# Performance work log

Hardware: AMD Instinct MI355X
Metric: run time of the kernel (lower is better)

## Reference

```python
"""Hybrid decoder residual block: parallel gated token mixers + squared-ReLU MLP, sandwich RMSNorm.

Per layer:
  h   = RMSNorm_pre_attn(x)
  one combined input projection of h -> [MLA q-latent | MLA kv-latent + rope key | diff q | diff k | diff v | gate logits]
  branch A: multi-head latent attention (low-rank q / kv compression, decoupled shared rotary key)
  branch B: differential attention (two causal softmax maps per head, weighted difference, learned lambda, per-head RMSNorm)
  each branch projected to D_MODEL, merged by per-channel sigmoid gates from h, then one output projection
  x   = x + RMSNorm_post_attn(y)
  x   = x + RMSNorm_post_mlp(relu(RMSNorm_pre_mlp(x) W_up)^2 W_down)

Inputs: x (BATCH, SEQ, D_MODEL) float32 and per-layer weights stacked on a leading DEPTH axis.
Output: (BATCH, SEQ, D_MODEL).
"""
import math
import jax, jax.numpy as jnp
from jax import lax

D_MODEL = 1024
BATCH = 8
SEQ = 2048
DEPTH = 1

N_MLA_HEADS = 8
D_MLA_NOPE = 64
D_MLA_ROPE = 32
D_MLA_V = 64
Q_LORA = 256
KV_LORA = 128
N_DIFF_HEADS = 8
D_DIFF_HEAD = 64
D_FF = 4 * D_MODEL
ROPE_THETA = 10000.0
Q_BLOCK = 128
EPS = 1e-6

C_QA = Q_LORA
C_KVA = KV_LORA + D_MLA_ROPE
C_DQ = 2 * N_DIFF_HEADS * D_DIFF_HEAD
C_DK = 2 * N_DIFF_HEADS * D_DIFF_HEAD
C_DV = N_DIFF_HEADS * 2 * D_DIFF_HEAD
C_GATE = 2 * D_MODEL
D_IN_TOTAL = C_QA + C_KVA + C_DQ + C_DK + C_DV + C_GATE
D_MLA_OUT = N_MLA_HEADS * D_MLA_V
D_DIFF_OUT = N_DIFF_HEADS * 2 * D_DIFF_HEAD


def rmsnorm(x, g):
    xf = x.astype(jnp.float32)
    y = xf * lax.rsqrt(jnp.mean(xf * xf, axis=-1, keepdims=True) + EPS)
    return (y * g.astype(jnp.float32)).astype(x.dtype)


def rope(x, pos):
    d = x.shape[-1]
    inv_freq = 1.0 / (ROPE_THETA ** (jnp.arange(0, d, 2, dtype=jnp.float32) / d))
    ang = pos[:, None] * inv_freq[None, :]
    cos = jnp.cos(ang)[None, :, None, :]
    sin = jnp.sin(ang)[None, :, None, :]
    xf = x.astype(jnp.float32)
    x1, x2 = xf[..., : d // 2], xf[..., d // 2:]
    out = jnp.concatenate([x1 * cos - x2 * sin, x2 * cos + x1 * sin], axis=-1)
    return out.astype(x.dtype)


def causal_softmax(q_blk, k_pre, q_start, scale):
    s = jnp.einsum('bqhd,bkhd->bhqk', q_blk, k_pre, preferred_element_type=jnp.float32) * scale
    nq, nk = q_blk.shape[1], k_pre.shape[1]
    mask = (q_start + jnp.arange(nq))[:, None] >= jnp.arange(nk)[None, :]
    s = jnp.where(mask[None, None], s, -jnp.inf)
    return jax.nn.softmax(s, axis=-1)


def block_causal_attention(q, k, v, scale, mix_probs):
    S = q.shape[1]
    outs = []
    for start in range(0, S, Q_BLOCK):
        end = start + Q_BLOCK
        p = causal_softmax(q[:, start:end], k[:, :end], start, scale)
        w = mix_probs(p).astype(v.dtype)
        outs.append(jnp.einsum('bhqk,bkhd->bqhd', w, v[:, :end]))
    return jnp.concatenate(outs, axis=1)


def setup_inputs(seed: int = 0) -> dict:
    key = jax.random.key(seed)
    ks = jax.random.split(key, 24)

    def dense(k, fan_in, fan_out):
        return jax.random.normal(k, (DEPTH, fan_in, fan_out), jnp.float32) * fan_in ** -0.5

    def gain(k, d):
        return 1.0 + 0.01 * jax.random.normal(k, (DEPTH, d), jnp.float32)

    return {
        "x": jax.random.normal(ks[0], (BATCH, SEQ, D_MODEL), jnp.float32),
        "pre_attn_g": gain(ks[1], D_MODEL),
        "w_in": dense(ks[2], D_MODEL, D_IN_TOTAL),
        "q_norm_g": gain(ks[3], Q_LORA),
        "w_q_b": dense(ks[4], Q_LORA, N_MLA_HEADS * (D_MLA_NOPE + D_MLA_ROPE)),
        "kv_norm_g": gain(ks[5], KV_LORA),
        "w_kv_b": dense(ks[6], KV_LORA, N_MLA_HEADS * (D_MLA_NOPE + D_MLA_V)),
        "lambda_q1": 0.1 * jax.random.normal(ks[7], (DEPTH, D_DIFF_HEAD), jnp.float32),
        "lambda_k1": 0.1 * jax.random.normal(ks[8], (DEPTH, D_DIFF_HEAD), jnp.float32),
        "lambda_q2": 0.1 * jax.random.normal(ks[9], (DEPTH, D_DIFF_HEAD), jnp.float32),
        "lambda_k2": 0.1 * jax.random.normal(ks[10], (DEPTH, D_DIFF_HEAD), jnp.float32),
        "subln_g": gain(ks[11], 2 * D_DIFF_HEAD),
        "w_br_mla": dense(ks[12], D_MLA_OUT, D_MODEL),
        "w_br_diff": dense(ks[13], D_DIFF_OUT, D_MODEL),
        "w_out": dense(ks[14], D_MODEL, D_MODEL),
        "post_attn_g": gain(ks[15], D_MODEL),
        "pre_mlp_g": gain(ks[16], D_MODEL),
        "w_mlp_up": dense(ks[17], D_MODEL, D_FF),
        "w_mlp_down": dense(ks[18], D_FF, D_MODEL),
        "post_mlp_g": gain(ks[19], D_MODEL),
    }


def reference(x, pre_attn_g, w_in, q_norm_g, w_q_b, kv_norm_g, w_kv_b,
              lambda_q1, lambda_k1, lambda_q2, lambda_k2, subln_g,
              w_br_mla, w_br_diff, w_out, post_attn_g, pre_mlp_g,
              w_mlp_up, w_mlp_down, post_mlp_g):
    B, S, _ = x.shape
    pos = jnp.arange(S, dtype=jnp.float32)
    splits = [C_QA, C_QA + C_KVA, C_QA + C_KVA + C_DQ, C_QA + C_KVA + C_DQ + C_DK,
              C_QA + C_KVA + C_DQ + C_DK + C_DV]
    mla_scale = 1.0 / math.sqrt(D_MLA_NOPE + D_MLA_ROPE)
    diff_scale = 1.0 / math.sqrt(D_DIFF_HEAD)

    for l in range(DEPTH):
        h = rmsnorm(x, pre_attn_g[l])
        proj = jnp.einsum('bsd,de->bse', h, w_in[l])
        qa, kva, dq, dk, dv, gate_logits = jnp.split(proj, splits, axis=-1)

        q = jnp.einsum('bsr,re->bse', rmsnorm(qa, q_norm_g[l]), w_q_b[l])
        q = q.reshape(B, S, N_MLA_HEADS, D_MLA_NOPE + D_MLA_ROPE)
        q_mla = jnp.concatenate([q[..., :D_MLA_NOPE], rope(q[..., D_MLA_NOPE:], pos)], axis=-1)
        c_kv, k_rope = kva[..., :KV_LORA], kva[..., KV_LORA:]
        k_rope = rope(k_rope[:, :, None, :], pos)
        kv = jnp.einsum('bsr,re->bse', rmsnorm(c_kv, kv_norm_g[l]), w_kv_b[l])
        kv = kv.reshape(B, S, N_MLA_HEADS, D_MLA_NOPE + D_MLA_V)
        k_nope, v_mla = kv[..., :D_MLA_NOPE], kv[..., D_MLA_NOPE:]
        k_mla = jnp.concatenate(
            [k_nope, jnp.broadcast_to(k_rope, (B, S, N_MLA_HEADS, D_MLA_ROPE))], axis=-1)
        o_mla = block_causal_attention(q_mla, k_mla, v_mla, mla_scale, lambda p: p)
        u_mla = jnp.einsum('bse,ed->bsd', o_mla.reshape(B, S, D_MLA_OUT), w_br_mla[l])

        lam_init = 0.8 - 0.6 * math.exp(-0.3 * l)
        lam = (jnp.exp(jnp.sum(lambda_q1[l].astype(jnp.float32) * lambda_k1[l].astype(jnp.float32)))
               - jnp.exp(jnp.sum(lambda_q2[l].astype(jnp.float32) * lambda_k2[l].astype(jnp.float32)))
               + lam_init)
        q_d = rope(dq.reshape(B, S, 2 * N_DIFF_HEADS, D_DIFF_HEAD), pos)
        k_d = rope(dk.reshape(B, S, 2 * N_DIFF_HEADS, D_DIFF_HEAD), pos)
        v_d = dv.reshape(B, S, N_DIFF_HEADS, 2 * D_DIFF_HEAD)

        def diff_mix(p):
            p = p.reshape(B, N_DIFF_HEADS, 2, p.shape[2], p.shape[3])
            return p[:, :, 0] - lam * p[:, :, 1]

        o_d = block_causal_attention(q_d, k_d, v_d, diff_scale, diff_mix)
        o_d = rmsnorm(o_d, subln_g[l]) * (1.0 - lam_init)
        u_diff = jnp.einsum('bse,ed->bsd', o_d.reshape(B, S, D_DIFF_OUT), w_br_diff[l])

        g_mla, g_diff = jnp.split(gate_logits, 2, axis=-1)
        mixed = jax.nn.sigmoid(g_mla) * u_mla + jax.nn.sigmoid(g_diff) * u_diff
        y = jnp.einsum('bsd,de->bse', mixed, w_out[l])
        x = x + rmsnorm(y, post_attn_g[l])

        h = rmsnorm(x, pre_mlp_g[l])
        m = jnp.square(jax.nn.relu(jnp.einsum('bsd,df->bsf', h, w_mlp_up[l])))
        m = jnp.einsum('bsf,fd->bsd', m, w_mlp_down[l])
        x = x + rmsnorm(m, post_mlp_g[l])
    return x
```

## Files before the change

kernel.hip:

```cpp
#include <hip/hip_runtime.h>
#include <hip/hip_cooperative_groups.h>
#include <cstdio>
#include <cstdint>
namespace cg = cooperative_groups;
#define MK_N_LAUNCHES 1
namespace pg8 {
#define PG8_LAS __attribute__((address_space(3)))
typedef unsigned short bf16_t;
typedef short bf16x8 __attribute__((ext_vector_type(8)));
typedef float f32x4 __attribute__((ext_vector_type(4)));
typedef unsigned u32x4 __attribute__((ext_vector_type(4)));
constexpr int BM = 256, BK = 64, HALF = 128, HTB = HALF * BK * 2  , STAGE_BYTES = 8 * HTB, NXCD = 8, WGM = 8;

__host__ __device__ __forceinline__ int lds_byte(int r, int c) { const int st = (r >> 4) * 2 + (c >> 5), rr = r & 15, cc = c & 31, ob = rr * 64 + cc * 2; return st * 1024 + (ob ^ (((ob >> 9) & 1) << 5)); }
__host__ __device__ __forceinline__ void stage_rc(int b, int& R, int& C) { const int st = b / 1024, sb = b % 1024, swz = sb ^ (((sb >> 9) & 1) << 5); R = (st >> 1) * 16 + swz / 64; C = (st & 1) * 32 + (swz % 64) / 2; }
__host__ __device__ __forceinline__ int perm32(int rho) { const int n = rho >> 4, i = rho & 15; return 8 * (i >> 2) + 4 * n + (i & 3); }

struct Unit { int pm, pn; };
struct Gemm { const bf16_t* A; const bf16_t* Bt; int M, N, K; };

struct StaticOrder {
    int nM, nN, nwg, G, c;
    __host__ __device__ void init(int M, int N, int G_, int c_) { nM = M / BM; nN = N / BM; nwg = nM * nN; G = G_; c = c_; }
    __host__ __device__ bool next(int i, Unit& u) const {
// ... 61 lines not shown
        PG8_WAIT_V(6); PG8_BAR;
    }
    for (;;) {
        const bool has_next = S.next(ui + 1, nxt);
        const char* nA = has_next ? (const char*)g.A + (size_t)nxt.pm * tstep : cA; const char* nB = has_next ? (const char*)g.Bt + (size_t)nxt.pn * tstep : cB;
        for (int t = 0; t < nt; t += 2) {
            const bool last = (t == nt - 2);
            const char* a1 = cA + (size_t)(t + 1) * kstep;
            const char* a2 = last ? nA : cA + (size_t)(t + 2) * kstep; const char* b2 = last ? nB : cB + (size_t)(t + 2) * kstep;
            const char* a3 = a2 + kstep; const char* b3 = b2 + kstep;
            if (last && has_next) S.a_ready(nxt);
            if constexpr (SP2) {
            PG8_LDB(B0, 0, 0); PG8_LDB(B1, 0, 1); PG8_SCHED; PG8_LDA(At, 0, 0); PG8_STAGE(PG8_SA(1, 1), a1 + hstep, voffA);
            PG8_WAIT_V(8); PG8_WAIT_L(0); PG8_BAR; PG8_MMA(0, 0, At, B0); PG8_MMA(0, 1, At, B1); PG8_BAR; PG8_SCHED;
            PG8_LDA(At, 0, 1); PG8_STAGE(PG8_SB(0, 0), b2, voffB); PG8_STAGE(PG8_SB(0, 1), b2 + hstep, voffB); PG8_STAGE(PG8_SA(0, 0), a2, voffA);
            PG8_WAIT_V(8); PG8_WAIT_L(0); PG8_BAR; PG8_MMA(1, 0, At, B0); PG8_MMA(1, 1, At, B1); PG8_BAR; PG8_SCHED;
            PG8_LDB(B0, 1, 0); PG8_LDB(B1, 1, 1); PG8_SCHED; PG8_LDA(At, 1, 0); PG8_STAGE(PG8_SA(0, 1), a2 + hstep, voffA);
            PG8_WAIT_V(8); PG8_WAIT_L(0); PG8_BAR; PG8_MMA(0, 0, At, B0); PG8_MMA(0, 1, At, B1); PG8_BAR; PG8_SCHED;
            PG8_LDA(At, 1, 1); PG8_STAGE(PG8_SB(1, 0), b3, voffB); PG8_STAGE(PG8_SB(1, 1), b3 + hstep, voffB); PG8_STAGE(PG8_SA(1, 0), a3, voffA);
            PG8_WAIT_V(8); PG8_WAIT_L(0); PG8_BAR; PG8_MMA(1, 0, At, B0); PG8_MMA(1, 1, At, B1); PG8_BAR; PG8_SCHED;
            } else {
            PG8_LDB(B0, 0, 0); PG8_SCHED; PG8_LDA(At, 0, 0); PG8_STAGE(PG8_SA(1, 1), a1 + hstep, voffA);
            PG8_WAIT_L(8); PG8_BAR; PG8_WAIT_L(0); PG8_MMA(0, 0, At, B0); PG8_BAR; PG8_SCHED;
            PG8_LDB(B1, 0, 1); PG8_STAGE(PG8_SB(0, 0), b2, voffB);
            PG8_BAR; PG8_WAIT_L(0); PG8_MMA(0, 1, At, B1); PG8_BAR;
            PG8_LDA(At, 0, 1); PG8_STAGE(PG8_SA(0, 0), a2, voffA);
            PG8_BAR; PG8_WAIT_L(0); PG8_MMA(1, 0, At, B0); PG8_BAR; PG8_SCHED;
            PG8_STAGE(PG8_SB(0, 1), b2 + hstep, voffB);
            PG8_WAIT_V(6); PG8_BAR; PG8_MMA(1, 1, At, B1); PG8_BAR;
            PG8_LDB(B0, 1, 0); PG8_SCHED; PG8_LDA(At, 1, 0); PG8_STAGE(PG8_SA(0, 1), a2 + hstep, voffA);
            PG8_WAIT_L(8); PG8_BAR; PG8_WAIT_L(0); PG8_MMA(0, 0, At, B0); PG8_BAR; PG8_SCHED;
            PG8_LDB(B1, 1, 1); PG8_STAGE(PG8_SB(1, 0), b3, voffB);
            PG8_BAR; PG8_WAIT_L(0); PG8_MMA(0, 1, At, B1); PG8_BAR;
            PG8_LDA(At, 1, 1); PG8_STAGE(PG8_SA(1, 0), a3, voffA);
            PG8_BAR; PG8_WAIT_L(0); PG8_MMA(1, 0, At, B0); PG8_BAR; PG8_SCHED;
            PG8_STAGE(PG8_SB(1, 1), b3 + hstep, voffB);
            PG8_WAIT_V(6); PG8_BAR; PG8_MMA(1, 1, At, B1); PG8_BAR;
            }
        }
        if constexpr (ALIGN_EPI) { if (wr == 0) PG8_BAR; }
        if constexpr (!Epi::AFTER_DRAIN) { E(acc, cur, wr, wc, fr, fq); S.done(cur); }
        if (!has_next) break;
#pragma unroll
        for (int a = 0; a < 2; ++a)
#pragma unroll
            for (int b = 0; b < 2; ++b)
#pragma unroll
                for (int m = 0; m < 4; ++m)
#pragma unroll
                    for (int n = 0; n < 2; ++n) acc[a][b][m][n] = (f32x4){0.f, 0.f, 0.f, 0.f};
        cur = nxt; cA = nA; cB = nB; ++ui;
        if constexpr (ALIGN_EPI) { if (wr == 1) PG8_BAR; }
    }
    PG8_WAIT_V(0);
    if constexpr (!ALIGN_EPI) { if (wr == 0) PG8_BAR; }
    PG8_BAR;
    if constexpr (Epi::AFTER_DRAIN) { E.fused(acc, cur, wr, wc, fr, fq, lds, wid, lane); S.done(cur); }
#undef PG8_SA
#undef PG8_SB
#undef PG8_STAGE
#undef PG8_LDA
#undef PG8_LDB
#undef PG8_MMA
#undef PG8_WAIT_V
#undef PG8_WAIT_L
#undef PG8_BAR
#undef PG8_SCHED
}
}

#ifndef MK_N_LAUNCHES
#define MK_N_LAUNCHES 1
#endif
#define DI __device__ __forceinline__
#define LAS __attribute__((address_space(3)))
constexpr int BATCH = 8, SEQ = 2048, DM = 1024, M = BATCH * SEQ, FF = 4096;
constexpr int NPROJ = 5632;
constexpr float EPS = 1e-6f, LOG2E = 1.4426950408889634f;
constexpr float QS_MLA = 0.10206207261596575f * LOG2E, QS_DIFF = 0.125f * LOG2E;
constexpr size_t MiB = 1u << 20;
constexpr size_t WS_WIN = 2 * MiB, WS_WUP = 13 * MiB, WS_WDOWN = 21 * MiB, WS_WBRD = 29 * MiB, WS_WOUT = 31 * MiB, WS_WBRM = 33 * MiB, WS_WQB = 34 * MiB, WS_WKVB = 34 * MiB + 512 * 1024;
constexpr size_t WS_QD = 36 * MiB, WS_KD = 68 * MiB, WS_VD = 100 * MiB, WS_QM = 132 * MiB, WS_KM = 156 * MiB, WS_VM = 180 * MiB, WS_QA = 196 * MiB, WS_CKV = 204 * MiB, WS_XN = 208 * MiB;
constexpr size_t WS_OM = WS_XN, WS_MIX = WS_KD, WS_T = WS_QM, WS_Y = WS_QM, WS_H = 36 * MiB, WS_MO = 164 * MiB, WS_CTL = 240 * MiB;
constexpr size_t CT_SSQ = 0, CT_SSKV = 256 * 1024, CT_SSY = 512 * 1024, CT_SSM = 1536 * 1024, CT_RD = 2560 * 1024, CT_RM = 3072 * 1024;
constexpr int LDS_BYTES = 147456;
constexpr int NPH = 10;

using pg8::f32x4; using pg8::u32x4; using pg8::bf16_t; using pg8::Unit;
typedef float f32x2_t __attribute__((ext_vector_type(2))); typedef __bf16 bf16x2_t __attribute__((ext_vector_type(2)));
DI unsigned cvt_pk_bf16(float lo, float hi) { const f32x2_t v = {lo, hi}; const bf16x2_t b = __builtin_convertvector(v, bf16x2_t); return __builtin_bit_cast(unsigned, b); }
typedef unsigned u32x2 __attribute__((ext_vector_type(2)));

DI u32x4 pack8(f32x4 a, f32x4 b) { u32x4 w; w.x = cvt_pk_bf16(a[0], a[1]); w.y = cvt_pk_bf16(a[2], a[3]); w.z = cvt_pk_bf16(b[0], b[1]); w.w = cvt_pk_bf16(b[2], b[3]); return w; }
DI u32x2 pack4(f32x4 a) { u32x2 w; w.x = cvt_pk_bf16(a[0], a[1]); w.y = cvt_pk_bf16(a[2], a[3]); return w; }
DI float bf_lo(unsigned w) { return __uint_as_float(w << 16); }
DI float bf_hi(unsigned w) { return __uint_as_float(w & 0xffff0000u); }
DI float sumsq4(f32x4 a) { return (a[0] * a[0] + a[1] * a[1]) + (a[2] * a[2] + a[3] * a[3]); }
DI float wave_sum(float v) {
#pragma unroll
    for (int o = 1; o < 64; o <<= 1) v += __shfl_xor(v, o);
    return v;
}
DI void rope4(f32x4& a, f32x4& b, const float* tab) {
    const f32x4 t0 = *(const f32x4*)tab, t1 = *(const f32x4*)(tab + 4);
    const f32x4 c = {t0[0], t0[2], t1[0], t1[2]}, s = {t0[1], t0[3], t1[1], t1[3]};
    const f32x4 lo = a * c - b * s, hi = b * c + a * s; a = lo; b = hi;
}
DI f32x4 sig4(f32x4 v) { f32x4 o;
#pragma unroll
    for (int e = 0; e < 4; ++e) o[e] = __builtin_amdgcn_rcpf(1.0f + __builtin_amdgcn_exp2f(-v[e] * LOG2E));
    return o; }

#define ACC_ARG const f32x4 (&acc)[2][2][4][2]
#define FOR_AM _Pragma("unroll") for (int ai = 0; ai < 2; ++ai) _Pragma("unroll") for (int m = 0; m < 4; ++m)
struct EpiProj {
    static constexpr bool PERM = true, AFTER_DRAIN = false;
    bf16_t *QA, *CKV, *KM, *QD, *KD, *VD, *G; float *ssq, *sskv; const float *RD, *RM;
    DI void operator()(ACC_ARG, const Unit& u, int wr, int wc, int fr, int fq) const {
        asm volatile("" : "+v"(fr), "+v"(fq));
        const int pn = u.pn, rb = u.pm * 256 + wr * 64 + fr, cw = wc * 32 + fq * 8;
        if (pn == 0) {
            FOR_AM { const int row = rb + ai * 128 + m * 16; float s = 0.f;
#pragma unroll
                for (int bj = 0; bj < 2; ++bj) { const f32x4 v0 = acc[ai][bj][m][0], v1 = acc[ai][bj][m][1]; s += sumsq4(v0) + sumsq4(v1);
                    *(u32x4*)(QA + (size_t)row * 256 + bj * 128 + cw) = pack8(v0, v1); }
                s += __shfl_xor(s, 16); s += __shfl_xor(s, 32); if (fq == 0) ssq[row * 4 + wc] = s; }
        } else if (pn == 1) {
            FOR_AM { const int row = rb + ai * 128 + m * 16; const f32x4 v0 = acc[ai][0][m][0], v1 = acc[ai][0][m][1];
                float s = sumsq4(v0) + sumsq4(v1);
                *(u32x4*)(CKV + (size_t)row * 128 + cw) = pack8(v0, v1);
                s += __shfl_xor(s, 16); s += __shfl_xor(s, 32); if (fq == 0) sskv[row * 4 + wc] = s;
                if (wc == 0) { f32x4 a = acc[ai][1][m][0], b = acc[ai][1][m][1]; const int pos = row & (SEQ - 1);
                    rope4(a, b, RM + (pos * 16 + 4 * fq) * 2); const u32x2 lo = pack4(a), hi = pack4(b);
#pragma unroll
                    for (int h = 0; h < 8; ++h) { bf16_t* kp = KM + (size_t)row * 768 + h * 96 + 64 + 4 * fq; *(u32x2*)kp = lo; *(u32x2*)(kp + 16) = hi; } } }
        } else if (pn < 10) {
            const bool isq = pn < 6; bf16_t* dst = isq ? QD : KD; const int ct = (isq ? pn - 2 : pn - 6) * 256; const float sc = isq ? QS_DIFF : 1.f;
            const int g = 4 * (wc & 1) + fq;
            FOR_AM { const int row = rb + ai * 128 + m * 16, pos = row & (SEQ - 1);
#pragma unroll
                for (int bj = 0; bj < 2; ++bj) { f32x4 a = acc[ai][bj][m][0], b = acc[ai][bj][m][1]; rope4(a, b, RD + (pos * 32 + 4 * g) * 2); a = a * sc; b = b * sc;
                    bf16_t* p = dst + (size_t)row * 1024 + ct + (2 * bj + (wc >> 1)) * 64 + 4 * g; *(u32x2*)p = pack4(a); *(u32x2*)(p + 32) = pack4(b); } }
        } else if (pn < 14) {
            FOR_AM { const int row = rb + ai * 128 + m * 16;
#pragma unroll
                for (int bj = 0; bj < 2; ++bj) *(u32x4*)(VD + (size_t)row * 1024 + (pn - 10) * 256 + bj * 128 + cw) = pack8(acc[ai][bj][m][0], acc[ai][bj][m][1]); }
        } else {
            FOR_AM { const int row = rb + ai * 128 + m * 16;
#pragma unroll
                for (int bj = 0; bj < 2; ++bj) *(u32x4*)(G + (size_t)row * 2048 + (pn - 14) * 256 + bj * 128 + cw) = pack8(sig4(acc[ai][bj][m][0]), sig4(acc[ai][bj][m][1])); }
        }
    }
};
struct EpiQ {
    static constexpr bool PERM = true, AFTER_DRAIN = false;
    const float* ssq; bf16_t* QM; const float* RM;
    DI void operator()(ACC_ARG, const Unit& u, int wr, int wc, int fr, int fq) const {
        asm volatile("" : "+v"(fr), "+v"(fq));
        const int pn = u.pn, rb = u.pm * 256 + wr * 64 + fr, cw = wc * 32 + fq * 8;
        FOR_AM { const int row = rb + ai * 128 + m * 16; const f32x4 s4 = *(const f32x4*)(ssq + row * 4);
            const float rs = rsqrtf(((s4[0] + s4[1]) + (s4[2] + s4[3])) * (1.f / 256.f) + EPS) * QS_MLA;
            if (pn < 2) {
#pragma unroll
                for (int bj = 0; bj < 2; ++bj) { const int c = pn * 256 + bj * 128 + cw;
                    *(u32x4*)(QM + (size_t)row * 768 + (c >> 6) * 96 + (c & 63)) = pack8(acc[ai][bj][m][0] * rs, acc[ai][bj][m][1] * rs); }
            } else { const int pos = row & (SEQ - 1);
#pragma unroll
// ... 47 lines not shown
    }
};
struct EpiF32SS {
    static constexpr bool PERM = true, AFTER_DRAIN = false;
    float* O; float* ss;
    DI void operator()(ACC_ARG, const Unit& u, int wr, int wc, int fr, int fq) const {
        asm volatile("" : "+v"(fr), "+v"(fq));
        const int rb = u.pm * 256 + wr * 64 + fr, cb = u.pn * 256 + wc * 32 + fq * 8;
        FOR_AM { const int row = rb + ai * 128 + m * 16; float s = 0.f;
#pragma unroll
            for (int bj = 0; bj < 2; ++bj) { const f32x4 v0 = acc[ai][bj][m][0], v1 = acc[ai][bj][m][1]; s += sumsq4(v0) + sumsq4(v1);
                float* op = O + (size_t)row * 1024 + cb + bj * 128; *(f32x4*)op = v0; *(f32x4*)(op + 4) = v1; }
            s += __shfl_xor(s, 16); s += __shfl_xor(s, 32); if (fq == 0) ss[row * 16 + u.pn * 4 + wc] = s; }
    }
};
struct EpiUp {
    static constexpr bool PERM = true, AFTER_DRAIN = false;
    bf16_t* H;
    DI void operator()(ACC_ARG, const Unit& u, int wr, int wc, int fr, int fq) const {
        asm volatile("" : "+v"(fr), "+v"(fq));
        const int rb = u.pm * 256 + wr * 64 + fr, cb = u.pn * 256 + wc * 32 + fq * 8;
        FOR_AM { const int row = rb + ai * 128 + m * 16;
#pragma unroll
            for (int bj = 0; bj < 2; ++bj) { f32x4 v0 = acc[ai][bj][m][0], v1 = acc[ai][bj][m][1];
#pragma unroll
                for (int e = 0; e < 4; ++e) { const float a = fmaxf(v0[e], 0.f), b = fmaxf(v1[e], 0.f); v0[e] = a * a; v1[e] = b * b; }
                *(u32x4*)(H + (size_t)row * FF + cb + bj * 128) = pack8(v0, v1); } }
    }
};

template <int MODE> DI int src_col(int c) {
    if (MODE == 0) return c;
    if (MODE == 1) {
        if (c < 256) return c;
        if (c < 512) { int p = c - 256; if (p < 128) return 256 + p; p -= 128; if (p >= 32) return -1; return 384 + 16 * ((p >> 2) & 1) + 4 * (p >> 3) + (p & 3); }
        if (c < 2560) { const int cr = c - 512, head = cr >> 6, p = cr & 63; return 416 + head * 64 + 32 * ((p >> 2) & 1) + 4 * (p >> 3) + (p & 3); }
        return c - 96;
    }
    if (c < 512) return (c >> 6) * 96 + (c & 63);
    const int cr = c - 512, head = cr >> 5, p = cr & 31; return head * 96 + 64 + 16 * ((p >> 2) & 1) + 4 * (p >> 3) + (p & 3);
}
template <int MODE> DI void transpose_item(const float* W, int K, int Nsrc, int Ngemm, bf16_t* WT, const float* gain, LAS float* scr, int item, int lane) {
    const int nblk = Ngemm / 32, kb = item / nblk, nb = item % nblk, k0 = 64 * kb, n0 = 32 * nb;
    const int sc = src_col<MODE>(n0 + (lane & 31));
#pragma unroll 8
    for (int i = 0; i < 32; ++i) { const int kk = 2 * i + (lane >> 5); float v = 0.f;
        if (sc >= 0) { v = W[(size_t)(k0 + kk) * Nsrc + sc]; if (gain) v *= gain[k0 + kk]; }
        scr[kk * 33 + (lane & 31)] = v; }
    asm volatile("s_waitcnt lgkmcnt(0)" ::: "memory");
    const int c = lane & 7;
#pragma unroll
    for (int j = 0; j < 4; ++j) { const int n = (lane >> 3) + 8 * j; const LAS float* s = scr + (8 * c) * 33 + n;
        u32x4 o; o.x = cvt_pk_bf16(s[0 * 33], s[1 * 33]); o.y = cvt_pk_bf16(s[2 * 33], s[3 * 33]); o.z = cvt_pk_bf16(s[4 * 33], s[5 * 33]); o.w = cvt_pk_bf16(s[6 * 33], s[7 * 33]);
        *(u32x4*)(WT + (size_t)(n0 + n) * K + k0 + 8 * c) = o; }
    asm volatile("s_waitcnt lgkmcnt(0)" ::: "memory");
}
DI void rope_entry(float* dst, int pos, float expo) {
    const float inv = __builtin_amdgcn_exp2f(-expo * 13.287712379549449f);
    const float ang = (float)pos * inv;
    const double rev = (double)ang * 0.15915494309189535;
    const float fr = (float)(rev - __builtin_rint(rev));
    dst[0] = __builtin_amdgcn_cosf(fr); dst[1] = __builtin_amdgcn_sinf(fr);
}
DI void rms_row_to_bf16(const float* xrow, const float* g, bf16_t* orow, int lane) {
    const f32x4* xr = (const f32x4*)xrow + lane; const f32x4* gr = (const f32x4*)g + lane;
    f32x4 v[4]; float s = 0.f;
#pragma unroll
    for (int j = 0; j < 4; ++j) { v[j] = xr[64 * j]; s += sumsq4(v[j]); }
    const float rs = rsqrtf(wave_sum(s) * (1.f / DM) + EPS);
    u32x2* o8 = (u32x2*)orow + lane;
#pragma unroll
    for (int j = 0; j < 4; ++j) o8[64 * j] = pack4(v[j] * rs * gr[64 * j]);
}

namespace att {
typedef short bf16x8 __attribute__((ext_vector_type(8)));
typedef short s16x4 __attribute__((ext_vector_type(4)));
typedef float f32x16 __attribute__((ext_vector_type(16)));
#define MFMA32(a, b, c) __builtin_amdgcn_mfma_f32_32x32x16_bf16((a), (b), (c), 0, 0, 0)
DI s16x4 vtr(const LAS unsigned char* p) { return __builtin_bit_cast(s16x4, __builtin_amdgcn_ds_read_tr16_b64_v4i16((LAS s16x4*)p)); }
DI bf16x8 packp(const f32x16& x, int s) { u32x4 w; w.x = cvt_pk_bf16(x[8 * s], x[8 * s + 1]); w.y = cvt_pk_bf16(x[8 * s + 2], x[8 * s + 3]); w.z = cvt_pk_bf16(x[8 * s + 4], x[8 * s + 5]); w.w = cvt_pk_bf16(x[8 * s + 6], x[8 * s + 7]); return __builtin_bit_cast(bf16x8, w); }

template <bool DIFF>
DI void attn_unit(const bf16_t* Q, const bf16_t* __restrict__ K, const bf16_t* __restrict__ V, bf16_t* O, int b, int h, int qb, LAS unsigned char* lds, float lam, const float* subg) {
    constexpr int DQK = DIFF ? 64 : 96, DV = DIFF ? 128 : 64, NKS = DQK / 16, NDB = DV / 32;
    constexpr int KPITCH = DQK * 2 + 16, VPITCH = DV * 2 + 64, KT = 64 * KPITCH, VT = 64 * VPITCH, NK = DIFF ? 2 : 1, BUF = NK * KT + VT;
    constexpr int ROWS = DIFF ? 128 : 256, QP = DIFF ? 1024 : 768, VP = DIFF ? 1024 : 512, NST = DIFF ? 4 : 3;
    const int tid = threadIdx.x, lane = tid & 63, r = lane & 31, hh = lane >> 5;
    const int wid = __builtin_amdgcn_readfirstlane(tid >> 6);
    const int wrow = DIFF ? (wid & 3) : wid, map = DIFF ? (wid >> 2) : 0;
    const int q0 = qb * ROWS, qw0 = q0 + 32 * wrow;
    const size_t rowbase = (size_t)b * SEQ;
    bf16x8 qf[NKS];
    { const bf16_t* Qp = Q + (rowbase + qw0 + r) * QP + (DIFF ? (2 * h + map) * 64 : h * 96) + hh * 8;
#pragma unroll
      for (int ks = 0; ks < NKS; ++ks) qf[ks] = *(const bf16x8*)(Qp + ks * 16); }
    const bf16_t* src[NST]; unsigned dst[NST]; size_t tstep[NST]; bool ok1 = true;
    if (DIFF) {
        const int kr = tid >> 3, kc = tid & 7;
        src[0] = K + (rowbase + kr) * 1024 + (2 * h) * 64 + kc * 8; src[1] = src[0] + 64; dst[0] = kr * KPITCH + kc * 16; dst[1] = KT + dst[0];
        const int vr = tid >> 4, vc = tid & 15;
        src[2] = V + (rowbase + vr) * 1024 + h * 128 + vc * 8; src[3] = src[2] + 32 * 1024; dst[2] = 2 * KT + vr * VPITCH + vc * 16; dst[3] = dst[2] + 32 * VPITCH;
        tstep[0] = tstep[1] = tstep[2] = tstep[3] = (size_t)64 * 1024;
    } else {
        const int r0 = tid / 12, c0 = tid % 12, id1 = tid + 512, r1 = id1 / 12, c1 = id1 % 12; ok1 = tid < 256;
        src[0] = K + (rowbase + r0) * 768 + h * 96 + c0 * 8; dst[0] = r0 * KPITCH + c0 * 16;
        src[1] = K + (rowbase + (ok1 ? r1 : 0)) * 768 + h * 96 + c1 * 8; dst[1] = r1 * KPITCH + c1 * 16;
        const int vr = tid >> 3, vc = tid & 7;
        src[2] = V + (rowbase + vr) * 512 + h * 64 + vc * 8; dst[2] = KT + vr * VPITCH + vc * 16;
        tstep[0] = tstep[1] = (size_t)64 * 768; tstep[2] = (size_t)64 * 512;
    }
    u32x4 st[NST];
#define ATT_LOAD(t) do { _Pragma("unroll") for (int i_ = 0; i_ < NST; ++i_) if (i_ != 1 || ok1) st[i_] = *(const u32x4*)(src[i_] + (size_t)(t) * tstep[i_]); } while (0)
#define ATT_STORE(bufp) do { _Pragma("unroll") for (int i_ = 0; i_ < NST; ++i_) if (i_ != 1 || ok1) *(LAS u32x4*)((bufp) + dst[i_]) = st[i_]; } while (0)
    f32x16 o[NDB];
#pragma unroll
    for (int db = 0; db < NDB; ++db)
#pragma unroll
        for (int i = 0; i < 16; ++i) o[db][i] = 0.f;
    float m_run = -INFINITY, l_run = 0.f;
    const int nt = (q0 + ROWS) / 64;
    const int i16 = lane & 15, q4 = i16 >> 2, pp = i16 & 3, g1 = (lane >> 4) & 1;
    ATT_LOAD(0); ATT_STORE(lds); __syncthreads();
    for (int t = 0; t < nt; ++t) {
        const bool more = t + 1 < nt;
        if (more) ATT_LOAD(t + 1);
        LAS unsigned char* buf = lds + (t & 1) * BUF;
        if (64 * t <= qw0) {
            const LAS unsigned char* Kb = buf + (DIFF ? map * KT : 0) + r * KPITCH + hh * 16;
            f32x16 x0, x1;
#pragma unroll
            for (int i = 0; i < 16; ++i) { x0[i] = 0.f; x1[i] = 0.f; }
#pragma unroll
            for (int ks = 0; ks < NKS; ++ks) {
                const bf16x8 a0 = *(const LAS bf16x8*)(Kb + ks * 32), a1 = *(const LAS bf16x8*)(Kb + 32 * KPITCH + ks * 32);
                x0 = MFMA32(a0, qf[ks], x0); x1 = MFMA32(a1, qf[ks], x1);
            }
            if (64 * t + 63 > qw0) {
                const int qi = qw0 + r, kb0 = 64 * t + 4 * hh;
#pragma unroll
                for (int i = 0; i < 16; ++i) { const int key = kb0 + (i & 3) + 8 * (i >> 2); if (key > qi) x0[i] = -INFINITY; if (key + 32 > qi) x1[i] = -INFINITY; }
            }
            float mx = fmaxf(x0[0], x1[0]);
#pragma unroll
            for (int i = 1; i < 16; ++i) mx = fmaxf(mx, fmaxf(x0[i], x1[i]));
            mx = fmaxf(mx, __shfl_xor(mx, 32));
            const float m_new = fmaxf(m_run, mx), alpha = __builtin_amdgcn_exp2f(m_run - m_new); m_run = m_new;
            float ps = 0.f;
#pragma unroll
            for (int i = 0; i < 16; ++i) { x0[i] = __builtin_amdgcn_exp2f(x0[i] - m_new); x1[i] = __builtin_amdgcn_exp2f(x1[i] - m_new); ps += x0[i] + x1[i]; }
            l_run = l_run * alpha + ps;
#pragma unroll
            for (int db = 0; db < NDB; ++db)
#pragma unroll
                for (int i = 0; i < 16; ++i) o[db][i] *= alpha;
            bf16x8 pk[2][2]; pk[0][0] = packp(x0, 0); pk[0][1] = packp(x0, 1); pk[1][0] = packp(x1, 0); pk[1][1] = packp(x1, 1);
            const LAS unsigned char* Vb = buf + NK * KT + (4 * hh + q4) * VPITCH + (16 * g1 + 4 * pp) * 2;
#pragma unroll
            for (int db = 0; db < NDB; ++db)
#pragma unroll
                for (int kb = 0; kb < 2; ++kb)
#pragma unroll
                    for (int s = 0; s < 2; ++s) {
                        const LAS unsigned char* vp = Vb + (32 * kb + 16 * s) * VPITCH + db * 64;
                        const s16x4 lo = vtr(vp), hi = vtr(vp + 8 * VPITCH);
                        const bf16x8 vf = __builtin_shufflevector(lo, hi, 0, 1, 2, 3, 4, 5, 6, 7);
                        o[db] = MFMA32(vf, pk[kb][s], o[db]);
                    }
        }
        if (more) ATT_STORE(lds + ((t + 1) & 1) * BUF);
        __syncthreads();
    }
#undef ATT_LOAD
#undef ATT_STORE
    const float l = l_run + __shfl_xor(l_run, 32), inv = 1.0f / l;
    if (DIFF) {
        LAS float* scr = (LAS float*)lds + wrow * 4096;
        if (map == 1) { const float f = lam * inv;
#pragma unroll
            for (int db = 0; db < NDB; ++db)
#pragma unroll
                for (int i = 0; i < 16; ++i) scr[(db * 16 + i) * 64 + lane] = o[db][i] * f; }
        __syncthreads();
        if (map == 0) { float ss = 0.f;
#pragma unroll
            for (int db = 0; db < NDB; ++db)
#pragma unroll
                for (int i = 0; i < 16; ++i) { const float v = o[db][i] * inv - scr[(db * 16 + i) * 64 + lane]; o[db][i] = v; ss += v * v; }
            ss += __shfl_xor(ss, 32);
            const float rs = rsqrtf(ss * (1.f / 128.f) + EPS) * 0.8f;
            bf16_t* op = O + (rowbase + qw0 + r) * 1024 + h * 128 + 4 * hh;
#pragma unroll
            for (int db = 0; db < NDB; ++db)
#pragma unroll
                for (int g = 0; g < 4; ++g) { const int d = 32 * db + 8 * g; const f32x4 gg = *(const f32x4*)(subg + d + 4 * hh);
                    const f32x4 v = {o[db][4 * g] * rs * gg[0], o[db][4 * g + 1] * rs * gg[1], o[db][4 * g + 2] * rs * gg[2], o[db][4 * g + 3] * rs * gg[3]};
                    *(u32x2*)(op + d) = pack4(v); } }
        __syncthreads();
    } else {
        bf16_t* op = O + (rowbase + qw0 + r) * 512 + h * 64 + 4 * hh;
#pragma unroll
        for (int db = 0; db < NDB; ++db)
#pragma unroll
            for (int g = 0; g < 4; ++g) { const f32x4 v = {o[db][4 * g] * inv, o[db][4 * g + 1] * inv, o[db][4 * g + 2] * inv, o[db][4 * g + 3] * inv};
                *(u32x2*)(op + 32 * db + 8 * g) = pack4(v); }
    }
}
}

struct Args { const float* in[20]; float* out; unsigned char* ws; int ph_lo, ph_hi; };
__global__ void __launch_bounds__(512, 2) fwd_megakernel(Args args) {
    extern __shared__ __attribute__((aligned(16))) unsigned char lds_raw[];
    LAS unsigned char* lds = (LAS unsigned char*)lds_raw;
    const int tid = threadIdx.x, lane = tid & 63, wave = __builtin_amdgcn_readfirstlane(tid >> 6);
    const int G = gridDim.x, bx = blockIdx.x;
    const int vcu = (G % 8 == 0) ? (bx % 8) * (G / 8) + bx / 8 : bx;
    unsigned char* ws = args.ws;
    const float* x = args.in[0];
    bf16_t *Win_t = (bf16_t*)(ws + WS_WIN), *Wup_t = (bf16_t*)(ws + WS_WUP), *Wdown_t = (bf16_t*)(ws + WS_WDOWN), *Wbrd_t = (bf16_t*)(ws + WS_WBRD), *Wout_t = (bf16_t*)(ws + WS_WOUT),
           *Wbrm_t = (bf16_t*)(ws + WS_WBRM), *Wqb_t = (bf16_t*)(ws + WS_WQB), *Wkvb_t = (bf16_t*)(ws + WS_WKVB);
    bf16_t *QD = (bf16_t*)(ws + WS_QD), *KD = (bf16_t*)(ws + WS_KD), *VD = (bf16_t*)(ws + WS_VD), *QM = (bf16_t*)(ws + WS_QM), *KM = (bf16_t*)(ws + WS_KM), *VM = (bf16_t*)(ws + WS_VM),
           *QA = (bf16_t*)(ws + WS_QA), *CKV = (bf16_t*)(ws + WS_CKV), *XN = (bf16_t*)(ws + WS_XN), *OM = (bf16_t*)(ws + WS_OM), *MIX = (bf16_t*)(ws + WS_MIX), *HB = (bf16_t*)(ws + WS_H);
    bf16_t* GB = (bf16_t*)args.out;
    float *Tb = (float*)(ws + WS_T), *Yb = (float*)(ws + WS_Y), *Mo = (float*)(ws + WS_MO);
    float *ssq = (float*)(ws + WS_CTL + CT_SSQ), *sskv = (float*)(ws + WS_CTL + CT_SSKV), *ssy = (float*)(ws + WS_CTL + CT_SSY), *ssm = (float*)(ws + WS_CTL + CT_SSM),
          *RD = (float*)(ws + WS_CTL + CT_RD), *RM = (float*)(ws + WS_CTL + CT_RM);
    const int lo = args.ph_lo, hi = args.ph_hi;
#define IN(k) (lo <= (k) && (k) < hi)
#if MK_N_LAUNCHES == 1
#define SEAM(k) do { if (IN(k) && IN((k) + 1)) cg::this_grid().sync(); } while (0)
#else
#define SEAM(k) do { } while (0)
#endif
    const int gw = vcu * 8 + wave, NGW = G * 8;

    if (IN(0)) {
        LAS float* scr = (LAS float*)(lds + wave * 16384);
        constexpr int I_IN = 16 * (NPROJ / 32), I_QB = 4 * 24, I_KVB = 2 * 32, I_BRM = 8 * 32, I_BRD = 16 * 32, I_OUT = 16 * 32, I_UP = 16 * 128, I_DN = 64 * 32;
        constexpr int NITEMS = I_IN + I_QB + I_KVB + I_BRM + I_BRD + I_OUT + I_UP + I_DN;
        for (int it = gw; it < NITEMS; it += NGW) {
            int r = it;
            if (r < I_IN) { transpose_item<1>(args.in[2], 1024, 5536, NPROJ, Win_t, nullptr, scr, r, lane); continue; } r -= I_IN;
            if (r < I_QB) { transpose_item<2>(args.in[4], 256, 768, 768, Wqb_t, args.in[3], scr, r, lane); continue; } r -= I_QB;
            if (r < I_KVB) { transpose_item<0>(args.in[6], 128, 1024, 1024, Wkvb_t, args.in[5], scr, r, lane); continue; } r -= I_KVB;
            if (r < I_BRM) { transpose_item<0>(args.in[12], 512, 1024, 1024, Wbrm_t, nullptr, scr, r, lane); continue; } r -= I_BRM;
            if (r < I_BRD) { transpose_item<0>(args.in[13], 1024, 1024, 1024, Wbrd_t, nullptr, scr, r, lane); continue; } r -= I_BRD;
            if (r < I_OUT) { transpose_item<0>(args.in[14], 1024, 1024, 1024, Wout_t, nullptr, scr, r, lane); continue; } r -= I_OUT;
            if (r < I_UP) { transpose_item<0>(args.in[17], 1024, 4096, 4096, Wup_t, nullptr, scr, r, lane); continue; } r -= I_UP;
            transpose_item<0>(args.in[18], 4096, 1024, 1024, Wdown_t, nullptr, scr, r, lane);
        }
        for (int e = vcu * 512 + tid; e < SEQ * 48; e += G * 512) {
            if (e < SEQ * 32) rope_entry(RD + 2 * e, e >> 5, (float)(e & 31) * (1.f / 32.f));
            else { const int e2 = e - SEQ * 32; rope_entry(RM + 2 * e2, e2 >> 4, (float)(e2 & 15) * (1.f / 16.f)); }
        }
        for (int m = gw; m < M; m += NGW) rms_row_to_bf16(x + (size_t)m * DM, args.in[1], XN + (size_t)m * DM, lane);
    }
    SEAM(0);
    if (IN(1)) {
        pg8::Gemm g{XN, Win_t, M, NPROJ, DM}; pg8::StaticOrder S; S.init(M, NPROJ, G, bx);
        EpiProj E{QA, CKV, KM, QD, KD, VD, GB, ssq, sskv, RD, RM};
        pg8::gemm_phase<EpiProj, pg8::StaticOrder, true, true>(lds, g, S, E);
    }
    SEAM(1);
    if (IN(2)) {
        { int kq = 256; asm volatile("" : "+s"(kq)); pg8::Gemm g{QA, Wqb_t, M, 768, kq}; pg8::StaticOrder S; S.init(M, 768, G, bx); EpiQ E{ssq, QM, RM};
          pg8::gemm_phase<EpiQ, pg8::StaticOrder, true, true>(lds, g, S, E); }
        { int kk = 128; asm volatile("" : "+s"(kk)); pg8::Gemm g{CKV, Wkvb_t, M, 1024, kk}; pg8::StaticOrder S; S.init(M, 1024, G, (bx + 192) % G); EpiKV E{sskv, KM, VM};
          pg8::gemm_phase<EpiKV, pg8::StaticOrder, true, true>(lds, g, S, E); }
    }
    SEAM(2);
    if (IN(3)) {
        float lam;
        { const float a = args.in[7][lane] * args.in[8][lane], b = args.in[9][lane] * args.in[10][lane];
          lam = __builtin_amdgcn_exp2f(wave_sum(a) * LOG2E) - __builtin_amdgcn_exp2f(wave_sum(b) * LOG2E) + 0.2f; }
        for (int v = vcu; v < 256; v += G) {
            const int bh = v >> 2, pr = v & 3, b = bh >> 3, h = bh & 7;
            att::attn_unit<false>(QM, KM, VM, OM, b, h, 7 - pr, lds, 0.f, nullptr);
            att::attn_unit<false>(QM, KM, VM, OM, b, h, pr, lds, 0.f, nullptr);
#pragma unroll 1
            for (int k = 0; k < 4; ++k) { const int p0 = 2 * pr + (k >> 1), qb = (k & 1) ? p0 : 15 - p0;
                att::attn_unit<true>(QD, KD, VD, QD, b, h, qb, lds, lam, args.in[11]); }
        }
    }
    SEAM(3);
    if (IN(4)) {
        { pg8::Gemm g{OM, Wbrm_t, M, DM, 512}; pg8::StaticOrder S; S.init(M, DM, G, bx); EpiBr1 E{GB, Tb};
          pg8::gemm_phase<EpiBr1, pg8::StaticOrder, true, true>(lds, g, S, E); }
        { pg8::Gemm g{QD, Wbrd_t, M, DM, DM}; pg8::StaticOrder S; S.init(M, DM, G, bx); EpiBr2 E{GB, Tb, MIX};
          pg8::gemm_phase<EpiBr2, pg8::StaticOrder, true, true>(lds, g, S, E); }
    }
    SEAM(4);
    if (IN(5)) {
        pg8::Gemm g{MIX, Wout_t, M, DM, DM}; pg8::StaticOrder S; S.init(M, DM, G, bx); EpiF32SS E{Yb, ssy};
        pg8::gemm_phase<EpiF32SS, pg8::StaticOrder, true, true>(lds, g, S, E);
    }
    SEAM(5);
    if (IN(6)) {
        const f32x4* g1 = (const f32x4*)args.in[15] + lane; const f32x4* g2 = (const f32x4*)args.in[16] + lane;
        for (int m = gw; m < M; m += NGW) {
            const f32x4* yr = (const f32x4*)(Yb + (size_t)m * DM) + lane; const f32x4* xr = (const f32x4*)(x + (size_t)m * DM) + lane;
            const f32x4* sp = (const f32x4*)(ssy + m * 16); const f32x4 sa = sp[0] + sp[1] + sp[2] + sp[3];
            const float rs1 = rsqrtf(((sa[0] + sa[1]) + (sa[2] + sa[3])) * (1.f / DM) + EPS);
            f32x4 v[4]; float s = 0.f;
#pragma unroll
            for (int j = 0; j < 4; ++j) { v[j] = xr[64 * j] + yr[64 * j] * rs1 * g1[64 * j]; s += sumsq4(v[j]); }
            f32x4* orow = (f32x4*)(args.out + (size_t)m * DM) + lane;
#pragma unroll
            for (int j = 0; j < 4; ++j) orow[64 * j] = v[j];
            const float rs2 = rsqrtf(wave_sum(s) * (1.f / DM) + EPS);
            u32x2* o8 = (u32x2*)(XN + (size_t)m * DM) + lane;
#pragma unroll
            for (int j = 0; j < 4; ++j) o8[64 * j] = pack4(v[j] * rs2 * g2[64 * j]);
        }
    }
    SEAM(6);
    if (IN(7)) {
        pg8::Gemm g{XN, Wup_t, M, FF, DM}; pg8::StaticOrder S; S.init(M, FF, G, bx); EpiUp E{HB};
        pg8::gemm_phase<EpiUp, pg8::StaticOrder, true, true>(lds, g, S, E);
    }
    SEAM(7);
    if (IN(8)) {
        pg8::Gemm g{HB, Wdown_t, M, DM, FF}; pg8::StaticOrder S; S.init(M, DM, G, bx); EpiF32SS E{Mo, ssm};
        pg8::gemm_phase<EpiF32SS, pg8::StaticOrder, true, true>(lds, g, S, E);
    }
    SEAM(8);
    if (IN(9)) {
        const f32x4* g3 = (const f32x4*)args.in[19] + lane;
        for (int m = gw; m < M; m += NGW) {
            const f32x4* mr = (const f32x4*)(Mo + (size_t)m * DM) + lane; f32x4* orow = (f32x4*)(args.out + (size_t)m * DM) + lane;
            const f32x4* sp = (const f32x4*)(ssm + m * 16); const f32x4 sa = sp[0] + sp[1] + sp[2] + sp[3];
            const float rs = rsqrtf(((sa[0] + sa[1]) + (sa[2] + sa[3])) * (1.f / DM) + EPS);
#pragma unroll
            for (int j = 0; j < 4; ++j) orow[64 * j] = orow[64 * j] + mr[64 * j] * rs * g3[64 * j];
        }
    }
#undef IN
#undef SEAM
}

extern "C" void kernel_launch(void* const* d_in, const int* in_sizes, int n_in, void* d_out, int out_size, void* d_ws, size_t ws_size, hipStream_t stream) {
    static int grid = 0;
    if (grid == 0) {
        if (n_in != 20 || out_size != M * DM || ws_size < 244 * MiB) { fprintf(stderr, "kernel_launch: unexpected problem (n_in %d, out %d, ws %zu)\n", n_in, out_size, ws_size); grid = -1; return; }
        if (hipFuncSetAttribute((const void*)fwd_megakernel, hipFuncAttributeMaxDynamicSharedMemorySize, LDS_BYTES) != hipSuccess) { fprintf(stderr, "kernel_launch: hipFuncSetAttribute failed\n"); grid = -1; return; }
        int dev = 0, cus = 0, per_cu = 0;
        (void)hipGetDevice(&dev); (void)hipDeviceGetAttribute(&cus, hipDeviceAttributeMultiprocessorCount, dev);
        (void)hipOccupancyMaxActiveBlocksPerMultiprocessor(&per_cu, (const void*)fwd_megakernel, 512, LDS_BYTES);
        (void)hipGetLastError();
        grid = cus * (per_cu > 0 ? per_cu : 1); if (grid > 256) grid = 256; if (grid < 8) grid = 8;
    }
    if (grid < 0) return;
    Args a{};
    for (int i = 0; i < 20; ++i) a.in[i] = (const float*)d_in[i];
    a.out = (float*)d_out; a.ws = (unsigned char*)d_ws;
#if MK_N_LAUNCHES == 1
    a.ph_lo = 0; a.ph_hi = NPH;
    void* kargs[] = {&a};
    hipError_t e = hipLaunchCooperativeKernel((const void*)fwd_megakernel, dim3(grid), dim3(512), kargs, LDS_BYTES, stream);
    if (e != hipSuccess) fprintf(stderr, "kernel_launch: cooperative launch failed: %s (grid %d)\n", hipGetErrorString(e), grid);
#else
    for (int ph = 0; ph < NPH; ++ph) { a.ph_lo = ph; a.ph_hi = ph + 1; hipLaunchKernelGGL(fwd_megakernel, dim3(grid), dim3(512), LDS_BYTES, stream, a); }
#endif
}
```

Baseline: 1.233 ms.

## Replace cooperative grid syncs with a hierarchical per-XCD atomic barrier

Every phase seam after the first now uses a custom two-level barrier instead of cg::this_grid().sync(). Blocks first count arrivals per XCD, then one leader per XCD arrives at a top-level counter. The barrier words are zeroed with a memset before each launch, and spin loops include a timeout escape. The change also adds a flag and a PROBE_PH launch path that can skip the differential-attention store for timing experiments, which is off by default. The aim is to reduce cross-die barrier latency, at the cost of relying on hand-written memory ordering and a fragile timeout fallback.

```diff
diff --git a/kernel.hip b/kernel.hip
--- a/kernel.hip
+++ b/kernel.hip
@@ -167,7 +167,8 @@
 constexpr size_t WS_WIN = 2 * MiB, WS_WUP = 13 * MiB, WS_WDOWN = 21 * MiB, WS_WBRD = 29 * MiB, WS_WOUT = 31 * MiB, WS_WBRM = 33 * MiB, WS_WQB = 34 * MiB, WS_WKVB = 34 * MiB + 512 * 1024;
 constexpr size_t WS_QD = 36 * MiB, WS_KD = 68 * MiB, WS_VD = 100 * MiB, WS_QM = 132 * MiB, WS_KM = 156 * MiB, WS_VM = 180 * MiB, WS_QA = 196 * MiB, WS_CKV = 204 * MiB, WS_XN = 208 * MiB;
 constexpr size_t WS_OM = WS_XN, WS_MIX = WS_KD, WS_T = WS_QM, WS_Y = WS_QM, WS_H = 36 * MiB, WS_MO = 164 * MiB, WS_CTL = 240 * MiB;
-constexpr size_t CT_SSQ = 0, CT_SSKV = 256 * 1024, CT_SSY = 512 * 1024, CT_SSM = 1536 * 1024, CT_RD = 2560 * 1024, CT_RM = 3072 * 1024;
+constexpr size_t CT_SSQ = 0, CT_SSKV = 256 * 1024, CT_SSY = 512 * 1024, CT_SSM = 1536 * 1024, CT_RD = 2560 * 1024, CT_RM = 3072 * 1024, CT_BAR = 3328 * 1024, BAR_BYTES = 16384;
+constexpr int MISC_OFF = 131072 + 64;
 constexpr int LDS_BYTES = 147456;
 constexpr int NPH = 10;
 
@@ -381,7 +382,7 @@
 DI bf16x8 packp(const f32x16& x, int s) { u32x4 w; w.x = cvt_pk_bf16(x[8 * s], x[8 * s + 1]); w.y = cvt_pk_bf16(x[8 * s + 2], x[8 * s + 3]); w.z = cvt_pk_bf16(x[8 * s + 4], x[8 * s + 5]); w.w = cvt_pk_bf16(x[8 * s + 6], x[8 * s + 7]); return __builtin_bit_cast(bf16x8, w); }
 
 template <bool DIFF>
-DI void attn_unit(const bf16_t* Q, const bf16_t* __restrict__ K, const bf16_t* __restrict__ V, bf16_t* O, int b, int h, int qb, LAS unsigned char* lds, float lam, const float* subg) {
+DI void attn_unit(const bf16_t* Q, const bf16_t* __restrict__ K, const bf16_t* __restrict__ V, bf16_t* O, int b, int h, int qb, LAS unsigned char* lds, float lam, const float* subg, bool do_store = true) {
     constexpr int DQK = DIFF ? 64 : 96, DV = DIFF ? 128 : 64, NKS = DQK / 16, NDB = DV / 32;
     constexpr int KPITCH = DQK * 2 + 16, VPITCH = DV * 2 + 64, KT = 64 * KPITCH, VT = 64 * VPITCH, NK = DIFF ? 2 : 1, BUF = NK * KT + VT;
     constexpr int ROWS = DIFF ? 128 : 256, QP = DIFF ? 1024 : 768, VP = DIFF ? 1024 : 512, NST = DIFF ? 4 : 3;
@@ -481,7 +482,7 @@
 #pragma unroll
                 for (int i = 0; i < 16; ++i) scr[(db * 16 + i) * 64 + lane] = o[db][i] * f; }
         __syncthreads();
-        if (map == 0) { float ss = 0.f;
+        if (map == 0 && do_store) { float ss = 0.f;
 #pragma unroll
             for (int db = 0; db < NDB; ++db)
 #pragma unroll
@@ -507,7 +508,75 @@
 }
 }
 
-struct Args { const float* in[20]; float* out; unsigned char* ws; int ph_lo, ph_hi; };
+#define XB_TMO      128
+#define XB_XCNT(j)  (256  + 64 * (j))
+#define XB_XSUB(j)  (1280 + 64 * (j))
+#define XB_XGEN(j)  (2304 + 64 * (j))
+#define XB_TOP      3328
+#define XB_TOPGEN   3392
+#define XCD_BAR_WORDS 3456
+#define XB_SPIN_CAP (1u << 18)
+
+__device__ __forceinline__ unsigned xb_ld(unsigned* p)              { return __hip_atomic_load(p, __ATOMIC_RELAXED, __HIP_MEMORY_SCOPE_AGENT); }
+__device__ __forceinline__ unsigned xb_add(unsigned* p, unsigned v) { return __hip_atomic_fetch_add(p, v, __ATOMIC_RELAXED, __HIP_MEMORY_SCOPE_AGENT); }
+__device__ __forceinline__ unsigned xb_xcc_id() { return (unsigned)__builtin_amdgcn_s_getreg((3 << 11) | 20) & 0xFu; }
+#define XB_SPIN(cond, bar) do { unsigned _sp = 0; while (cond) { __builtin_amdgcn_s_sleep(1); \
+    if ((++_sp & 255u) == 0u) { if (xb_ld(&(bar)[XB_TMO])) break; if (_sp > XB_SPIN_CAP) { atomicAdd(&(bar)[XB_TMO], 1u); break; } } } } while (0)
+
+struct XcdBarrier {
+    unsigned* bar; unsigned x;
+    volatile LAS unsigned* st;
+};
+
+__device__ __forceinline__ XcdBarrier xcd_barrier_post(unsigned* bar, volatile LAS unsigned* st) {
+    XcdBarrier b; b.bar = bar; b.x = xb_xcc_id(); b.st = st;
+    if (threadIdx.x == 0) (void)xb_add(&bar[XB_XCNT(b.x)], 1u);
+    return b;
+}
+__device__ __forceinline__ void xcd_barrier_complete(unsigned* bar, unsigned x, unsigned& nloc, unsigned& nx) {
+    const unsigned G = gridDim.x * gridDim.y * gridDim.z;
+    unsigned sum, cnt, mine, sp = 0u;
+    for (;;) {
+        sum = 0u; cnt = 0u; mine = 0u;
+#pragma unroll
+        for (unsigned j = 0; j < 16; ++j) { const unsigned c = xb_ld(&bar[XB_XCNT(j)]); sum += c; cnt += (c > 0u) ? 1u : 0u; mine = (j == x) ? c : mine; }
+        if (sum == G) break;
+        __builtin_amdgcn_s_sleep(1);
+        if ((++sp & 255u) == 0u) { if (xb_ld(&bar[XB_TMO])) break; if (sp > XB_SPIN_CAP) { atomicAdd(&bar[XB_TMO], 1u); break; } }
+    }
+    nloc = mine > 0u ? mine : 1u; nx = cnt > 0u ? cnt : 1u;
+}
+
+__device__ __forceinline__ void xcd_barrier(const XcdBarrier& b) {
+    asm volatile("s_waitcnt vmcnt(0)" ::: "memory");
+    __syncthreads();
+    if (threadIdx.x == 0) {
+        unsigned* bar = b.bar;
+        __builtin_amdgcn_s_waitcnt(0);
+        unsigned nloc = b.st[0], nx = b.st[1];
+        if (nloc == 0u) { xcd_barrier_complete(bar, b.x, nloc, nx); b.st[0] = nloc; b.st[1] = nx; }
+        const unsigned old = xb_add(&bar[XB_XSUB(b.x)], 1u);
+        const unsigned gen = old / nloc;
+        if (old + 1u == (gen + 1u) * nloc) {
+            __builtin_amdgcn_fence(__ATOMIC_RELEASE, "agent");
+            asm volatile("s_waitcnt vmcnt(0)" ::: "memory");
+            const unsigned og = xb_add(&bar[XB_TOP], 1u);
+            const unsigned tg = og / nx;
+            if (og + 1u == (tg + 1u) * nx) xb_add(&bar[XB_TOPGEN], 1u);
+            else XB_SPIN(xb_ld(&bar[XB_TOPGEN]) == tg, bar);
+            __builtin_amdgcn_fence(__ATOMIC_ACQUIRE, "agent");
+            xb_add(&bar[XB_XGEN(b.x)], 1u);
+            asm volatile("s_waitcnt vmcnt(0)" ::: "memory");
+        } else {
+            XB_SPIN(xb_ld(&bar[XB_XGEN(b.x)]) == gen, bar);
+            __builtin_amdgcn_fence(__ATOMIC_ACQUIRE, "agent");
+            asm volatile("s_waitcnt vmcnt(0)" ::: "memory");
+        }
+    }
+    __syncthreads();
+}
+
+struct Args { const float* in[20]; float* out; unsigned char* ws; int ph_lo, ph_hi, flags, pad; };
 __global__ void __launch_bounds__(512, 2) fwd_megakernel(Args args) {
     extern __shared__ __attribute__((aligned(16))) unsigned char lds_raw[];
     LAS unsigned char* lds = (LAS unsigned char*)lds_raw;
@@ -527,7 +596,11 @@
     const int lo = args.ph_lo, hi = args.ph_hi;
 #define IN(k) (lo <= (k) && (k) < hi)
 #if MK_N_LAUNCHES == 1
-#define SEAM(k) do { if (IN(k) && IN((k) + 1)) cg::this_grid().sync(); } while (0)
+    volatile LAS unsigned* MISC = (volatile LAS unsigned*)(lds + MISC_OFF);
+    if (tid < 2) MISC[tid] = 0u;
+    __syncthreads();
+    const XcdBarrier bar = xcd_barrier_post((unsigned*)(ws + WS_CTL + CT_BAR), MISC);
+#define SEAM(k) do { if (IN(k) && IN((k) + 1)) { if ((k) == 0) cg::this_grid().sync(); else xcd_barrier(bar); } } while (0)
 #else
 #define SEAM(k) do { } while (0)
 #endif
@@ -578,7 +651,7 @@
             att::attn_unit<false>(QM, KM, VM, OM, b, h, pr, lds, 0.f, nullptr);
 #pragma unroll 1
             for (int k = 0; k < 4; ++k) { const int p0 = 2 * pr + (k >> 1), qb = (k & 1) ? p0 : 15 - p0;
-                att::attn_unit<true>(QD, KD, VD, QD, b, h, qb, lds, lam, args.in[11]); }
+                att::attn_unit<true>(QD, KD, VD, QD, b, h, qb, lds, lam, args.in[11], (args.flags & 1) == 0); }
         }
     }
     SEAM(3);
@@ -654,10 +727,15 @@
     a.out = (float*)d_out; a.ws = (unsigned char*)d_ws;
 #if MK_N_LAUNCHES == 1
     a.ph_lo = 0; a.ph_hi = NPH;
+    if (hipMemsetAsync((unsigned char*)d_ws + WS_CTL + CT_BAR, 0, BAR_BYTES, stream) != hipSuccess) { fprintf(stderr, "kernel_launch: memset of the barrier words failed\n"); return; }
     void* kargs[] = {&a};
     hipError_t e = hipLaunchCooperativeKernel((const void*)fwd_megakernel, dim3(grid), dim3(512), kargs, LDS_BYTES, stream);
     if (e != hipSuccess) fprintf(stderr, "kernel_launch: cooperative launch failed: %s (grid %d)\n", hipGetErrorString(e), grid);
 #else
-    for (int ph = 0; ph < NPH; ++ph) { a.ph_lo = ph; a.ph_hi = ph + 1; hipLaunchKernelGGL(fwd_megakernel, dim3(grid), dim3(512), LDS_BYTES, stream, a); }
+    for (int ph = 0; ph < NPH; ++ph) { a.ph_lo = ph; a.ph_hi = ph + 1;
+#ifdef PROBE_PH
+        if (ph == PROBE_PH) { a.flags = 1; hipLaunchKernelGGL(fwd_megakernel, dim3(grid), dim3(512), LDS_BYTES, stream, a); a.flags = 0; }
 #endif
-}
+        hipLaunchKernelGGL(fwd_megakernel, dim3(grid), dim3(512), LDS_BYTES, stream, a); }
+#endif
+}
```

After: 1.016 ms. 17.6% less time.
